# Optimization experiments

Hardware: AMD Instinct MI355X
Metric: run time of the kernel (lower is better)

The kernel has to match this reference:

```python
"""Hybrid interleaved decoder trunk: DEPTH layers, layer i uses token mixer (i mod 3).

Inputs : x (BATCH, SEQ, D_MODEL), mem (BATCH, N_MEM, D_MODEL), plus learned parameters.
Output : (BATCH, SEQ, D_MODEL).

Layer i (sandwich norm, single sub-layer):
  h = RMSNorm_pre(x)
  [mixer columns | memory-query columns | gate z] = h @ W_in      (one combined projection)
  y = silu(z) * concat(mixer_i(...), memory_cross_attention(q_mem))
  x = x + RMSNorm_post(y @ W_out[i])
mixer 0: chunked causal gMLP spatial gating   u * (W_s v + b), 8 groups x 128x128 lower-triangular W_s
mixer 1: short gated convolution               B * conv3(C * h)
mixer 2: gated DeltaNet (chunked WY delta rule) with short causal conv on q/k/v, per-head decay
"""
import math
import jax
import jax.numpy as jnp
from jax import lax

D_MODEL = 1024
BATCH = 4
SEQ = 8192
DEPTH = 4

N_MEM = 256
N_MIXERS = 3
EPS = 1e-6

D_MIX = D_MODEL
XA_HEADS = 4
XA_HEAD_DIM = 128
D_XA = XA_HEADS * XA_HEAD_DIM
D_CAT = D_MIX + D_XA
D_GATE = D_CAT

GM_CHUNK = 128
GM_GROUPS = 8
GM_GROUP_DIM = D_MIX // GM_GROUPS

SC_WIDTH = 3

DN_HEADS = 8
DN_HEAD_DIM = D_MIX // DN_HEADS
DN_CONV = 4
DN_CHUNK = 64

N_LAYERS_A = (DEPTH + 2) // N_MIXERS
N_LAYERS_B = (DEPTH + 1) // N_MIXERS
N_LAYERS_C = DEPTH // N_MIXERS

A_IN = 2 * D_MIX + D_XA + D_GATE
B_IN = 3 * D_MIX + D_XA + D_GATE
C_IN = 3 * D_MIX + 2 * DN_HEADS + D_XA + D_GATE


def rmsnorm(x, w):
    xf = x.astype(jnp.float32)
    y = xf * lax.rsqrt(jnp.mean(xf * xf, axis=-1, keepdims=True) + EPS)
    return (y * w.astype(jnp.float32)).astype(x.dtype)


def layernorm(x, w, b):
    xf = x.astype(jnp.float32)
    xc = xf - jnp.mean(xf, axis=-1, keepdims=True)
    y = xc * lax.rsqrt(jnp.mean(xc * xc, axis=-1, keepdims=True) + EPS)
    return (y * w.astype(jnp.float32) + b.astype(jnp.float32)).astype(x.dtype)


def l2norm(x):
    xf = x.astype(jnp.float32)
    return xf * lax.rsqrt(jnp.sum(xf * xf, axis=-1, keepdims=True) + EPS)


def causal_depthwise_conv(x, w):
    K = w.shape[0]
    S = x.shape[1]
    xp = jnp.pad(x, ((0, 0), (K - 1, 0), (0, 0)))
    y = xp[:, 0:S] * w[0]
    for k in range(1, K):
        y = y + xp[:, k:k + S] * w[k]
    return y


def memory_attention(q, mem_k, mem_v):
    B, S, _ = q.shape
    qh = q.reshape(B, S, XA_HEADS, XA_HEAD_DIM)
    s = jnp.einsum("bshd,bmhd->bhsm", qh, mem_k).astype(jnp.float32) * (XA_HEAD_DIM ** -0.5)
    p = jax.nn.softmax(s, axis=-1).astype(q.dtype)
    o = jnp.einsum("bhsm,bmhd->bshd", p, mem_v)
    return o.reshape(B, S, D_XA)


def chunked_causal_gmlp(u, v, ln_w, ln_b, w_s, b_s):
    B, S, _ = u.shape
    n_chunks = S // GM_CHUNK
    u = jax.nn.gelu(u)
    v = layernorm(jax.nn.gelu(v), ln_w, ln_b)
    vc = v.reshape(B, n_chunks, GM_CHUNK, GM_GROUPS, GM_GROUP_DIM)
    causal = jnp.tril(jnp.ones((GM_CHUNK, GM_CHUNK), dtype=bool))
    ws = jnp.where(causal[None], w_s, jnp.zeros_like(w_s))
    sp = jnp.einsum("gts,bnsgc->bntgc", ws, vc) + b_s.T[:, :, None]
    return u * sp.reshape(B, S, D_MIX)


def chunk_gated_delta_rule(q, k, v, g, beta):
    B, S, H, D = q.shape
    C = DN_CHUNK
    N = S // C

    def to_chunks(t):
        t = t.reshape((B, N, C, H) + t.shape[3:])
        return jnp.moveaxis(t, 3, 1)

    qc, kc, vc = to_chunks(q), to_chunks(k), to_chunks(v)
    gc, bc = to_chunks(g), to_chunks(beta)
    gcum = jnp.cumsum(gc, axis=-1)
    incl = jnp.tril(jnp.ones((C, C), dtype=bool))
    strict = jnp.tril(jnp.ones((C, C), dtype=bool), k=-1)
    decay = jnp.exp(jnp.where(incl, gcum[..., :, None] - gcum[..., None, :], -jnp.inf))
    kb = kc * bc[..., None]
    a_mat = jnp.where(strict, jnp.einsum("bhnid,bhnjd->bhnij", kb, kc) * decay, 0.0)
    eye = jnp.eye(C, dtype=q.dtype)
    t_mat = lax.linalg.triangular_solve(eye + a_mat, jnp.broadcast_to(eye, a_mat.shape),
                                        left_side=True, lower=True, unit_diagonal=True)
    u_c = jnp.einsum("bhnij,bhnjd->bhnid", t_mat, vc * bc[..., None])
    w_c = jnp.einsum("bhnij,bhnjd->bhnid", t_mat, kb * jnp.exp(gcum)[..., None])
    qk = jnp.einsum("bhnid,bhnjd->bhnij", qc, kc) * decay
    q_dec = qc * jnp.exp(gcum)[..., None]
    k_dec = kc * jnp.exp(gcum[..., -1:] - gcum)[..., None]
    g_last = jnp.exp(gcum[..., -1])
    xs = tuple(jnp.moveaxis(t, 2, 0) for t in (q_dec, qk, u_c, w_c, k_dec, g_last))

    def step(state, inp):
        q_i, qk_i, u_i, w_i, k_i, gl_i = inp
        v_new = u_i - jnp.einsum("bhcd,bhde->bhce", w_i, state)
        o_i = (jnp.einsum("bhcd,bhde->bhce", q_i, state)
               + jnp.einsum("bhij,bhje->bhie", qk_i, v_new))
        state = state * gl_i[..., None, None] + jnp.einsum("bhcd,bhce->bhde", k_i, v_new)
        return state, o_i

    state0 = jnp.zeros((B, H, D, D), dtype=q.dtype)
    _, o = lax.scan(step, state0, xs)
    o = jnp.transpose(o, (1, 0, 3, 2, 4))
    return o.reshape(B, S, H, D)


def gated_deltanet(qkv, a, b, conv_w, a_log, dt_bias, o_norm_w):
    B, S, _ = qkv.shape
    dtype = qkv.dtype
    qkv = jax.nn.silu(causal_depthwise_conv(qkv, conv_w))
    q, k, v = jnp.split(qkv, 3, axis=-1)
    shp = (B, S, DN_HEADS, DN_HEAD_DIM)
    q = l2norm(q.reshape(shp)) * (DN_HEAD_DIM ** -0.5)
    k = l2norm(k.reshape(shp))
    v = v.reshape(shp).astype(jnp.float32)
    beta = jax.nn.sigmoid(b.astype(jnp.float32))
    g = -jnp.exp(a_log.astype(jnp.float32)) * jax.nn.softplus(
        a.astype(jnp.float32) + dt_bias.astype(jnp.float32))
    o = chunk_gated_delta_rule(q, k, v, g, beta)
    o = rmsnorm(o, o_norm_w)
    return o.reshape(B, S, D_MIX).astype(dtype)


def branch_a(h, w_in, ln_w, ln_b, w_s, b_s, mem_k, mem_v):
    u, v, qx, z = jnp.split(h @ w_in, [D_MIX, 2 * D_MIX, 2 * D_MIX + D_XA], axis=-1)
    y = chunked_causal_gmlp(u, v, ln_w, ln_b, w_s, b_s)
    return jnp.concatenate([y, memory_attention(qx, mem_k, mem_v)], axis=-1) * jax.nn.silu(z)


def branch_b(h, w_in, conv_w, mem_k, mem_v):
    bg, cg, hv, qx, z = jnp.split(h @ w_in, [D_MIX, 2 * D_MIX, 3 * D_MIX, 3 * D_MIX + D_XA], axis=-1)
    y = bg * causal_depthwise_conv(cg * hv, conv_w)
    return jnp.concatenate([y, memory_attention(qx, mem_k, mem_v)], axis=-1) * jax.nn.silu(z)


def branch_c(h, w_in, conv_w, a_log, dt_bias, o_norm_w, mem_k, mem_v):
    c0 = 3 * D_MIX
    qkv, a, b, qx, z = jnp.split(
        h @ w_in, [c0, c0 + DN_HEADS, c0 + 2 * DN_HEADS, c0 + 2 * DN_HEADS + D_XA], axis=-1)
    y = gated_deltanet(qkv, a, b, conv_w, a_log, dt_bias, o_norm_w)
    return jnp.concatenate([y, memory_attention(qx, mem_k, mem_v)], axis=-1) * jax.nn.silu(z)


def setup_inputs(seed: int = 0) -> dict:
    key = jax.random.key(seed)
    ks = jax.random.split(key, 20)
    f32 = jnp.float32

    def normal(k, shape, scale):
        return jax.random.normal(k, shape, f32) * scale

    def gain(k, shape):
        return 1.0 + 0.02 * jax.random.normal(k, shape, f32)

    a_coef = jax.random.uniform(ks[17], (N_LAYERS_C, DN_HEADS), f32, 1.0, 16.0)
    dt = jnp.exp(jax.random.uniform(ks[18], (N_LAYERS_C, DN_HEADS), f32,
                                    math.log(1e-3), math.log(1e-1)))
    return {
        "x": normal(ks[0], (BATCH, SEQ, D_MODEL), 1.0),
        "mem": normal(ks[1], (BATCH, N_MEM, D_MODEL), 1.0),
        "mem_norm_w": gain(ks[2], (D_MODEL,)),
        "w_mem_kv": normal(ks[3], (D_MODEL, 2 * D_XA), D_MODEL ** -0.5),
        "norm_pre": gain(ks[4], (DEPTH, D_MODEL)),
        "norm_post": gain(ks[5], (DEPTH, D_MODEL)),
        "w_out": normal(ks[6], (DEPTH, D_CAT, D_MODEL), D_CAT ** -0.5),
        "a_w_in": normal(ks[7], (N_LAYERS_A, D_MODEL, A_IN), D_MODEL ** -0.5),
        "a_ln_w": gain(ks[8], (N_LAYERS_A, D_MIX)),
        "a_ln_b": normal(ks[9], (N_LAYERS_A, D_MIX), 0.02),
        "a_w_s": normal(ks[10], (N_LAYERS_A, GM_GROUPS, GM_CHUNK, GM_CHUNK), 0.5 * GM_CHUNK ** -0.5),
        "a_b_s": gain(ks[11], (N_LAYERS_A, GM_GROUPS, GM_CHUNK)),
        "b_w_in": normal(ks[12], (N_LAYERS_B, D_MODEL, B_IN), D_MODEL ** -0.5),
        "b_conv_w": normal(ks[13], (N_LAYERS_B, SC_WIDTH, D_MIX), SC_WIDTH ** -0.5),
        "c_w_in": normal(ks[14], (N_LAYERS_C, D_MODEL, C_IN), D_MODEL ** -0.5),
        "c_conv_w": normal(ks[15], (N_LAYERS_C, DN_CONV, 3 * D_MIX), DN_CONV ** -0.5),
        "c_a_log": jnp.log(a_coef),
        "c_dt_bias": dt + jnp.log(-jnp.expm1(-dt)),
        "c_o_norm_w": gain(ks[16], (N_LAYERS_C, DN_HEAD_DIM)),
    }


def reference(x, mem, mem_norm_w, w_mem_kv, norm_pre, norm_post, w_out,
              a_w_in, a_ln_w, a_ln_b, a_w_s, a_b_s,
              b_w_in, b_conv_w,
              c_w_in, c_conv_w, c_a_log, c_dt_bias, c_o_norm_w):
    B = mem.shape[0]
    mem_k, mem_v = jnp.split(rmsnorm(mem, mem_norm_w) @ w_mem_kv, 2, axis=-1)
    mem_k = mem_k.reshape(B, N_MEM, XA_HEADS, XA_HEAD_DIM)
    mem_v = mem_v.reshape(B, N_MEM, XA_HEADS, XA_HEAD_DIM)
    for i in range(DEPTH):
        kind, j = i % N_MIXERS, i // N_MIXERS
        h = rmsnorm(x, norm_pre[i])
        if kind == 0:
            y = branch_a(h, a_w_in[j], a_ln_w[j], a_ln_b[j], a_w_s[j], a_b_s[j], mem_k, mem_v)
        elif kind == 1:
            y = branch_b(h, b_w_in[j], b_conv_w[j], mem_k, mem_v)
        else:
            y = branch_c(h, c_w_in[j], c_conv_w[j], c_a_log[j], c_dt_bias[j], c_o_norm_w[j],
                         mem_k, mem_v)
        x = x + rmsnorm(y @ w_out[i], norm_post[i])
    return x
```

## Files before the change

### kernel.hip

```cpp
#include <hip/hip_runtime.h>
#include <hip/hip_cooperative_groups.h>
#include <cstdio>
namespace cg = cooperative_groups;

#define DI __device__ __forceinline__
typedef unsigned short bf16_t;
typedef short bf16x8 __attribute__((ext_vector_type(8)));
typedef float f32x4 __attribute__((ext_vector_type(4)));
typedef unsigned u32x4 __attribute__((ext_vector_type(4)));
typedef unsigned u32x2 __attribute__((ext_vector_type(2)));

constexpr int NTOK = 32768;
constexpr float EPS = 1e-6f;
constexpr int LDS_BYTES = 161856;
constexpr int OPS_STRIDE = 73728;

constexpr size_t SZ_W1A = 2560ull * 1024 * 2, SZ_W1B = 3584ull * 1024 * 2, SZ_W1C = 3840ull * 1024 * 2;
constexpr size_t OFF_W1_0 = 0;
constexpr size_t OFF_W1_1 = OFF_W1_0 + SZ_W1A;
constexpr size_t OFF_W1_2 = OFF_W1_1 + SZ_W1B;
constexpr size_t OFF_W1_3 = OFF_W1_2 + SZ_W1C;
constexpr size_t SZ_W2 = 1536ull * 1024 * 2;
constexpr size_t OFF_W2 = OFF_W1_3 + SZ_W1A;
constexpr size_t OFF_WO = OFF_W2 + 4 * SZ_W2;
constexpr size_t OFF_WM = OFF_WO + 4 * SZ_W2;
constexpr size_t OFF_WS = OFF_WM + 2097152;
constexpr size_t OFF_HMEM = OFF_WS + 524288;
constexpr size_t OFF_KIMG = OFF_HMEM + 2097152;
constexpr size_t OFF_VIMG = OFF_KIMG + 1048576;
constexpr size_t OFF_AB = OFF_VIMG + 1048576;
constexpr size_t OFF_SSQ = OFF_AB + 2097152;
constexpr size_t OFF_GL = OFF_SSQ + 1048576;
constexpr size_t OFF_ST = OFF_GL + 65536;
constexpr size_t OFF_STASH = OFF_ST + 2097152;
constexpr size_t OFF_BAR = OFF_STASH + 131072;
constexpr size_t OFF_PRM = OFF_BAR + 65536;
constexpr size_t OFF_H = OFF_PRM + 131072;
constexpr size_t OFF_MIX = OFF_H + 67108864;
constexpr size_t OFF_BIG = OFF_MIX + 100663296;
constexpr size_t BIG_VT = 67108864, BIG_QX = 134217728, BIG_OPS = 117440512;
static_assert(OFF_BIG + 268435456ull <= 536870912ull, "workspace overflow");

struct Params {
  const float *x, *mem, *mem_norm_w, *w_mem_kv, *norm_pre, *norm_post, *w_out, *a_w_in, *a_ln_w, *a_ln_b, *a_w_s, *a_b_s,
      *b_w_in, *b_conv_w, *c_w_in, *c_conv_w, *c_a_log, *c_dt_bias, *c_o_norm_w;
  float* out;
  char* ws;
};

typedef float f32x2 __attribute__((ext_vector_type(2)));
typedef __bf16 bf16x2_t __attribute__((ext_vector_type(2)));
DI unsigned pk2(float lo, float hi) { f32x2 v = {lo, hi}; bf16x2_t b = __builtin_convertvector(v, bf16x2_t); return __builtin_bit_cast(unsigned, b); }
DI float lo2f(unsigned p) { return __uint_as_float(p << 16); }
DI float hi2f(unsigned p) { return __uint_as_float(p & 0xffff0000u); }
DI float bf2f(bf16_t v) { return __uint_as_float(((unsigned)v) << 16); }
DI bf16_t f2bf(float f) { return (bf16_t)(pk2(f, 0.f) & 0xffffu); }
DI int zoff() { int z; asm volatile("s_mov_b32 %0, 0" : "=s"(z)); return z; }
DI int obid() { int r; asm volatile("s_mov_b32 %0, %1" : "=s"(r) : "s"(blockIdx.x)); return r; }
DI int ogrid() { int r; asm volatile("s_mov_b32 %0, %1" : "=s"(r) : "s"(gridDim.x)); return r; }
template <class T> DI T* lp(T* p) { return (T*)((char*)p + zoff()); }
DI int otid() { int t; asm volatile("v_mov_b32 %0, %1" : "=v"(t) : "v"(threadIdx.x)); return t; }
DI float wsum(float v) {
#pragma unroll
  for (int o = 32; o; o >>= 1) v += __shfl_xor(v, o);
  return v;
}
DI float sigmoidf_(float x) { return __builtin_amdgcn_rcpf(1.f + __expf(-x)); }
DI float siluf_(float x) { return x * sigmoidf_(x); }
DI float geluf_(float x) { const float u = 0.7978845608028654f * (x + 0.044715f * x * x * x); return x * sigmoidf_(2.f * u); }
DI f32x4 mfma16(bf16x8 a, bf16x8 b, f32x4 c) { return __builtin_amdgcn_mfma_f32_16x16x32_bf16(a, b, c, 0, 0, 0); }
DI bf16x8 pack8(f32x4 a, f32x4 b) {
  u32x4 p; p[0] = pk2(a[0], a[1]); p[1] = pk2(a[2], a[3]); p[2] = pk2(b[0], b[1]); p[3] = pk2(b[2], b[3]);
  return __builtin_bit_cast(bf16x8, p);
}
DI void unpack8(u32x4 p, float* v) {
#pragma unroll
  for (int i = 0; i < 4; i++) { v[2 * i] = lo2f(p[i]); v[2 * i + 1] = hi2f(p[i]); }
}

#define LAS __attribute__((address_space(3)))
constexpr int G_BM = 256, G_BK = 64, G_HALF = 128, G_HTB = G_HALF * G_BK * 2, G_NXCD = 8, G_WGM = 8;
DI int lds_byte(int r, int c) { const int st = (r >> 4) * 2 + (c >> 5), rr = r & 15, cc = c & 31, ob = rr * 64 + cc * 2; return st * 1024 + (ob ^ (((ob >> 9) & 1) << 5)); }
DI void stage_rc(int b, int& R, int& C) { const int st = b / 1024, sb = b % 1024, swz = sb ^ (((sb >> 9) & 1) << 5); R = (st >> 1) * 16 + swz / 64; C = (st & 1) * 32 + (swz % 64) / 2; }
struct UnitOrder {
  int nM, nN, nwg, G, c;
  DI void init(int M, int N, int G_, int c_) { nM = M / G_BM; nN = N / G_BM; nwg = nM * nN; G = G_; c = c_; }
  DI bool next(int i, int& pm, int& pn) const {
    const long L = (long)i * G + c; if (L >= nwg) return false;
    int wgid = (int)L; { const int q = nwg / G_NXCD, r = nwg % G_NXCD, xcd = wgid % G_NXCD, off = wgid / G_NXCD; wgid = (xcd < r ? xcd * (q + 1) : r * (q + 1) + (xcd - r) * q) + off; }
    const int nig = G_WGM * nN, gid = wgid / nig, fm = gid * G_WGM, gsz = (nM - fm) < G_WGM ? (nM - fm) : G_WGM;
    pm = fm + ((wgid % nig) % gsz); pn = (wgid % nig) / gsz; return true;
  }
};
template <class Epi>
DI void gemm_phase(const bf16_t* __restrict__ A, const bf16_t* __restrict__ Bt, int M, int N, int K, const Epi& epi, char* smem, int asplit = -1, int gG = -1, int gC = 0) {
  const int bx_ = obid(), G_ = ogrid(); (void)bx_; (void)G_;
  A = lp(A);
  Bt = lp(Bt);
  smem += zoff();
  LAS unsigned char* lds = (LAS unsigned char*)smem;
  const int tid = otid(), wid = __builtin_amdgcn_readfirstlane(tid >> 6), lane = tid & 63, wr = wid >> 2, wc = wid & 3, fr = lane & 15, fq = lane >> 4;
  const int nt = K / G_BK;
  unsigned voff[2];
#pragma unroll
  for (int i = 0; i < 2; ++i) { int R, C; stage_rc(tid * 16 + i * 8192, R, C); voff[i] = (unsigned)(R * K + C) * 2u; }
  const size_t kstep = (size_t)(G_BK * 2);
  const size_t hstep = (size_t)G_HALF * K * 2;
  const size_t tstep = 2 * hstep;
  const unsigned ldsw = (unsigned)wid * 1024u;
  const int aoff = lds_byte(wr * 64 + fr, fq * 8), boff = lds_byte(wc * 32 + fr, fq * 8);
#define PG8_SA(b, h) (((b) * 2 + (h)) * G_HTB)
#define PG8_SB(b, h) ((4 + (b) * 2 + (h)) * G_HTB)
#define PG8_STAGE(bufoff, gbase) do { _Pragma("unroll") for (int _i = 0; _i < 2; ++_i) \
    __builtin_amdgcn_global_load_lds((const unsigned*)((const char*)(gbase) + voff[_i]), (LAS unsigned*)(lds + (bufoff) + ldsw + _i * 8192), 16, 0, 0); } while (0)
#define PG8_LDA(dst, b, h) do { _Pragma("unroll") for (int m = 0; m < 4; ++m) _Pragma("unroll") for (int k = 0; k < 2; ++k) dst[m][k] = *(const LAS bf16x8*)(lds + PG8_SA(b, h) + aoff + m * 2048 + k * 1024); } while (0)
#define PG8_LDB(dst, b, h) do { _Pragma("unroll") for (int n = 0; n < 2; ++n) _Pragma("unroll") for (int k = 0; k < 2; ++k) dst[n][k] = *(const LAS bf16x8*)(lds + PG8_SB(b, h) + boff + n * 2048 + k * 1024); } while (0)
#define PG8_MMA(ai, bj, At, Bt_) do { __builtin_amdgcn_s_setprio(1); _Pragma("unroll") for (int m = 0; m < 4; ++m) _Pragma("unroll") for (int n = 0; n < 2; ++n) _Pragma("unroll") for (int k = 0; k < 2; ++k) \
    acc[ai][bj][m][n] = __builtin_amdgcn_mfma_f32_16x16x32_bf16(Bt_[n][k], At[m][k], acc[ai][bj][m][n], 0, 0, 0); __builtin_amdgcn_s_setprio(0); } while (0)
#define PG8_WAIT_V(n) asm volatile("s_waitcnt vmcnt(" #n ")" ::: "memory")
#define PG8_WAIT_L(n) asm volatile("s_waitcnt lgkmcnt(" #n ")" ::: "memory")
#define PG8_BAR __builtin_amdgcn_s_barrier()
#define PG8_SCHED __builtin_amdgcn_sched_barrier(0)
#define PG8_AROW(pm) ((size_t)(asplit < 0 ? (pm) * 256 : (((pm) >> 4) << 13) + asplit + (((pm) & 15) << 8)))
  UnitOrder S; S.init(M, N, gG < 0 ? G_ : gG, gG < 0 ? bx_ : gC);
  int cpm, cpn, npm = 0, npn = 0, ui = 0;
  if (!S.next(0, cpm, cpn)) return;
  f32x4 acc[2][2][4][2];
#pragma unroll
  for (int a = 0; a < 2; ++a)
#pragma unroll
    for (int b = 0; b < 2; ++b)
#pragma unroll
      for (int m = 0; m < 4; ++m)
#pragma unroll
        for (int n = 0; n < 2; ++n) acc[a][b][m][n] = (f32x4){0.f, 0.f, 0.f, 0.f};
  bf16x8 At[4][2], B0[2][2], B1[2][2];
  const char* cA = (const char*)A + PG8_AROW(cpm) * K * 2; const char* cB = (const char*)Bt + (size_t)cpn * tstep;
  PG8_STAGE(PG8_SB(0, 0), cB); PG8_STAGE(PG8_SA(0, 0), cA); PG8_STAGE(PG8_SB(0, 1), cB + hstep); PG8_STAGE(PG8_SA(0, 1), cA + hstep);
  if (wr == 1) PG8_BAR;
  PG8_WAIT_V(4); PG8_BAR;
  PG8_STAGE(PG8_SB(1, 0), cB + kstep); PG8_STAGE(PG8_SA(1, 0), cA + kstep); PG8_STAGE(PG8_SB(1, 1), cB + hstep + kstep);
  PG8_WAIT_V(6); PG8_BAR;
  for (;;) {
    const bool has_next = S.next(ui + 1, npm, npn);
    const char* nA = has_next ? (const char*)A + PG8_AROW(npm) * K * 2 : cA; const char* nB = has_next ? (const char*)Bt + (size_t)npn * tstep : cB;
    for (int t = 0; t < nt; t += 2) {
      const bool last = (t == nt - 2);
      const char* a1 = cA + (size_t)(t + 1) * kstep;
      const char* a2 = last ? nA : cA + (size_t)(t + 2) * kstep; const char* b2 = last ? nB : cB + (size_t)(t + 2) * kstep;
      const char* a3 = a2 + kstep; const char* b3 = b2 + kstep;
      PG8_LDB(B0, 0, 0); PG8_SCHED; PG8_LDA(At, 0, 0); PG8_STAGE(PG8_SA(1, 1), a1 + hstep);
      PG8_WAIT_L(8); PG8_BAR; PG8_WAIT_L(0); PG8_MMA(0, 0, At, B0); PG8_BAR; PG8_SCHED;
      PG8_LDB(B1, 0, 1); PG8_STAGE(PG8_SB(0, 0), b2);
      PG8_BAR; PG8_WAIT_L(0); PG8_MMA(0, 1, At, B1); PG8_BAR;
      PG8_LDA(At, 0, 1); PG8_STAGE(PG8_SA(0, 0), a2);
      PG8_BAR; PG8_WAIT_L(0); PG8_MMA(1, 0, At, B0); PG8_BAR; PG8_SCHED;
      PG8_STAGE(PG8_SB(0, 1), b2 + hstep);
      PG8_WAIT_V(6); PG8_BAR; PG8_MMA(1, 1, At, B1); PG8_BAR;
      PG8_LDB(B0, 1, 0); PG8_SCHED; PG8_LDA(At, 1, 0); PG8_STAGE(PG8_SA(0, 1), a2 + hstep);
      PG8_WAIT_L(8); PG8_BAR; PG8_WAIT_L(0); PG8_MMA(0, 0, At, B0); PG8_BAR; PG8_SCHED;
      PG8_LDB(B1, 1, 1); PG8_STAGE(PG8_SB(1, 0), b3);
      PG8_BAR; PG8_WAIT_L(0); PG8_MMA(0, 1, At, B1); PG8_BAR;
      PG8_LDA(At, 1, 1); PG8_STAGE(PG8_SA(1, 0), a3);
      PG8_BAR; PG8_WAIT_L(0); PG8_MMA(1, 0, At, B0); PG8_BAR; PG8_SCHED;
      PG8_STAGE(PG8_SB(1, 1), b3 + hstep);
      PG8_WAIT_V(6); PG8_BAR; PG8_MMA(1, 1, At, B1); PG8_BAR;
    }
    if constexpr (Epi::PRELOAD) {
#pragma unroll
      for (int ai = 0; ai < 2; ++ai) {
        u32x4 pre[4][2][2];
#pragma unroll
        for (int m = 0; m < 4; ++m)
#pragma unroll
          for (int bj = 0; bj < 2; ++bj)
#pragma unroll
            for (int n = 0; n < 2; ++n)
              pre[m][bj][n] = epi.pre(cpm * 256 + ai * 128 + wr * 64 + m * 16 + fr, cpn * 256 + bj * 128 + wc * 32 + n * 16 + fq * 4);
        __builtin_amdgcn_sched_barrier(0);
#pragma unroll
        for (int m = 0; m < 4; ++m)
#pragma unroll
          for (int bj = 0; bj < 2; ++bj)
#pragma unroll
            for (int n = 0; n < 2; ++n)
              epi.fin(cpm * 256 + ai * 128 + wr * 64 + m * 16 + fr, cpn * 256 + bj * 128 + wc * 32 + n * 16 + fq * 4, acc[ai][bj][m][n], pre[m][bj][n]);
      }
    } else {
#pragma unroll
    for (int ai = 0; ai < 2; ++ai)
#pragma unroll
      for (int m = 0; m < 4; ++m)
#pragma unroll
        for (int bj = 0; bj < 2; ++bj)
#pragma unroll
          for (int n = 0; n < 2; ++n)
            epi(cpm * 256 + ai * 128 + wr * 64 + m * 16 + fr, cpn * 256 + bj * 128 + wc * 32 + n * 16 + fq * 4, acc[ai][bj][m][n]);
    }
    if (!has_next) break;
#pragma unroll
    for (int a = 0; a < 2; ++a)
#pragma unroll
      for (int b = 0; b < 2; ++b)
#pragma unroll
        for (int m = 0; m < 4; ++m)
#pragma unroll
          for (int n = 0; n < 2; ++n) acc[a][b][m][n] = (f32x4){0.f, 0.f, 0.f, 0.f};
    cpm = npm; cpn = npn; cA = nA; cB = nB; ++ui;
  }
  PG8_WAIT_V(0);
  if (wr == 0) PG8_BAR;
  PG8_BAR;
#undef PG8_SA
#undef PG8_SB
#undef PG8_STAGE
#undef PG8_LDA
#undef PG8_LDB
#undef PG8_MMA
#undef PG8_WAIT_V
#undef PG8_WAIT_L
#undef PG8_BAR
#undef PG8_SCHED
#undef PG8_AROW
}

struct EpiMem {
  static constexpr bool PRELOAD = false;
  bf16_t *kimg, *vimg;
  DI void operator()(int row, int col, f32x4 v) const {
    const int b = row >> 8, m = row & 255;
    const int cb = __builtin_amdgcn_readfirstlane(col & ~127);
    if (cb < 512) {
      const int head = col >> 7, d = col & 127;
      const int mt = m >> 4, n = m & 15, ks = d >> 5, jq = (d & 31) >> 3, j = d & 7;
      bf16_t* p = kimg + (size_t)(b * 4 + head) * 32768 + ((mt * 4 + ks) * 64 + jq * 16 + n) * 8 + j;
      *(u32x2*)p = (u32x2){pk2(v[0], v[1]), pk2(v[2], v[3])};
    } else {
      const int c2 = col - 512, head = c2 >> 7, d0 = c2 & 127;
      const int kk = m >> 5, mm = m & 31, j = 4 * (mm >> 4) + (mm & 3), jq = (mm & 15) >> 2;
#pragma unroll
      for (int i = 0; i < 4; i++) {
        const int d = d0 + i, dt = d >> 4, r = d & 15;
        vimg[(size_t)(b * 4 + head) * 32768 + ((dt * 8 + kk) * 64 + jq * 16 + r) * 8 + j] = f2bf(v[i]);
      }
    }
  }
};
struct EpiA1 {
  static constexpr bool PRELOAD = false;
  bf16_t *U, *VT, *QX;
  DI void operator()(int row, int col, f32x4 v) const {
    const int cb = __builtin_amdgcn_readfirstlane(col & ~127);
    if (cb < 1024) {
      *(u32x2*)(U + (size_t)row * 1024 + col) = (u32x2){pk2(geluf_(v[0]), geluf_(v[1])), pk2(geluf_(v[2]), geluf_(v[3]))};
    } else if (cb < 2048) {
      const int c = col - 1024, chunk = row >> 7, s = row & 127;
#pragma unroll
      for (int i = 0; i < 4; i++) VT[(((size_t)chunk * 1024 + c + i) << 7) + s] = f2bf(geluf_(v[i]));
    } else {
      *(u32x2*)(QX + (size_t)row * 512 + (col - 2048)) = (u32x2){pk2(v[0], v[1]), pk2(v[2], v[3])};
    }
  }
};
struct EpiPlain {
  static constexpr bool PRELOAD = false;
  bf16_t* R; int ld;
  DI void operator()(int row, int col, f32x4 v) const { *(u32x2*)(R + (size_t)row * ld + col) = (u32x2){pk2(v[0], v[1]), pk2(v[2], v[3])}; }
};
struct EpiC1 {
  static constexpr bool PRELOAD = false;
  bf16_t* R; float* ab; int hfoff;
  DI void operator()(int row, int col, f32x4 v) const {
    const int cb = __builtin_amdgcn_readfirstlane(col & ~127);
    if (cb < 3584) *(u32x2*)(R + (size_t)row * 3584 + col) = (u32x2){pk2(v[0], v[1]), pk2(v[2], v[3])};
    else if (cb == 3584 && col < 3600) *(f32x4*)(ab + (size_t)(((row >> 12) << 13) + hfoff + (row & 4095)) * 16 + (col - 3584)) = v;
  }
};
struct EpiGate {
  static constexpr bool PRELOAD = true;
  bf16_t* Y; const float* __restrict__ ssq; const float* __restrict__ onw; int isC, col0, hfoff;
  DI int tokof(int row) const { return hfoff < 0 ? row : ((row >> 12) << 13) + hfoff + (row & 4095); }
  DI u32x4 pre(int row, int col) const {
    const int tok = tokof(row), yc = col + col0;
    const u32x2 m = *(const u32x2*)(Y + (size_t)tok * 1536 + yc);
    float q = 0.f;
    if (isC && __builtin_amdgcn_readfirstlane(yc & ~127) < 1024) q = ssq[(size_t)tok * 8 + (yc >> 7)];
    return (u32x4){m[0], m[1], __float_as_uint(q), 0u};
  }
  DI void fin(int row, int col, f32x4 v, u32x4 pr) const {
    const int tok = tokof(row), yc = col + col0;
    float a0 = lo2f(pr[0]), a1 = hi2f(pr[0]), a2 = lo2f(pr[1]), a3 = hi2f(pr[1]);
    if (isC && __builtin_amdgcn_readfirstlane(yc & ~127) < 1024) {
      const float r = rsqrtf(__uint_as_float(pr[2]) * (1.f / 128.f) + EPS);
      const f32x4 w = *(const f32x4*)(onw + (yc & 127));
      a0 *= r * w[0]; a1 *= r * w[1]; a2 *= r * w[2]; a3 *= r * w[3];
    }
    *(u32x2*)(Y + (size_t)tok * 1536 + yc) = (u32x2){pk2(a0 * siluf_(v[0]), a1 * siluf_(v[1])), pk2(a2 * siluf_(v[2]), a3 * siluf_(v[3]))};
  }
  DI void operator()(int row, int col, f32x4 v) const { fin(row, col, v, pre(row, col)); }
};
struct EpiOut {
  static constexpr bool PRELOAD = false;
  bf16_t* O;
  DI void operator()(int row, int col, f32x4 v) const { *(u32x2*)(O + (size_t)row * 1024 + col) = (u32x2){pk2(v[0], v[1]), pk2(v[2], v[3])}; }
};

#define LDS_BAR() do { asm volatile("s_waitcnt lgkmcnt(0)" ::: "memory"); __builtin_amdgcn_s_barrier(); asm volatile("" ::: "memory"); } while (0)
DI void conv_seg(const float* __restrict__ src, int ld, int col0, int ncols, bf16_t* __restrict__ dst, int K, char* smem) {
  const int bx_ = obid(), G_ = ogrid();
  smem += zoff();
  float* tile = (float*)smem;
  const int tid = otid();
  const int ntj = (ncols + 63) >> 6, ntk = K >> 6, nt = ntj * ntk;
  const int jj = tid & 63, k0 = tid >> 6;
  float r[8];
  int t = bx_;
  if (t < nt) {
    const int tj = t % ntj, tk = t / ntj;
    const bool ok = (tj * 64 + jj) < ncols;
#pragma unroll
    for (int i = 0; i < 8; i++) r[i] = ok ? src[(size_t)(tk * 64 + k0 + 8 * i) * ld + col0 + tj * 64 + jj] : 0.f;
  }
  for (; t < nt; t += G_) {
    const int tj = t % ntj, tk = t / ntj;
#pragma unroll
    for (int i = 0; i < 8; i++) tile[(k0 + 8 * i) * 65 + jj] = r[i];
    LDS_BAR();
    if (t + G_ < nt) {
      const int t2 = t + G_, tj2 = t2 % ntj, tk2 = t2 / ntj;
      const bool ok = (tj2 * 64 + jj) < ncols;
#pragma unroll
      for (int i = 0; i < 8; i++) r[i] = ok ? src[(size_t)(tk2 * 64 + k0 + 8 * i) * ld + col0 + tj2 * 64 + jj] : 0.f;
    }
    {
      const int kk2 = (tid & 31) * 2, j2 = tid >> 5;
#pragma unroll
      for (int i = 0; i < 4; i++) {
        const int j = j2 + 16 * i;
        if (tj * 64 + j < ncols) *(unsigned*)(dst + (size_t)(tj * 64 + j) * K + tk * 64 + kk2) = pk2(tile[kk2 * 65 + j], tile[(kk2 + 1) * 65 + j]);
      }
    }
    LDS_BAR();
  }
}

DI void rmsnorm_rows(const float* __restrict__ x, const float* __restrict__ w, bf16_t* __restrict__ h, int nrows) {
  const int bx_ = obid(), G_ = ogrid(); (void)bx_; (void)G_;
  x = lp(x);
  w = lp(w);
  h = lp(h);
  const int lane = otid() & 63, wid = otid() >> 6;
  f32x4 wv[4];
#pragma unroll
  for (int i = 0; i < 4; i++) wv[i] = *(const f32x4*)(w + i * 256 + lane * 4);
  for (int row = bx_ * 8 + wid; row < nrows; row += G_ * 8) {
    f32x4 v[4]; float ss = 0.f;
#pragma unroll
    for (int i = 0; i < 4; i++) { v[i] = *(const f32x4*)(x + (size_t)row * 1024 + i * 256 + lane * 4); ss += v[i][0] * v[i][0] + v[i][1] * v[i][1] + v[i][2] * v[i][2] + v[i][3] * v[i][3]; }
    ss = wsum(ss);
    const float r = rsqrtf(ss * (1.f / 1024.f) + EPS);
#pragma unroll
    for (int i = 0; i < 4; i++)
      *(u32x2*)(h + (size_t)row * 1024 + i * 256 + lane * 4) = (u32x2){pk2(v[i][0] * r * wv[i][0], v[i][1] * r * wv[i][1]), pk2(v[i][2] * r * wv[i][2], v[i][3] * r * wv[i][3])};
  }
}

DI void norm_phase(const bf16_t* __restrict__ O, const float* xin, float* xout, const float* __restrict__ wpost, const float* __restrict__ wpre, bf16_t* __restrict__ h) {
  const int bx_ = obid(), G_ = ogrid(); (void)bx_; (void)G_;
  O = lp(O);
  xin = lp(xin);
  xout = lp(xout);
  wpost = lp(wpost);
  wpre = lp(wpre);
  h = lp(h);
  const int lane = otid() & 63, wid = otid() >> 6;
  f32x4 wp[4], wq[4];
#pragma unroll
  for (int i = 0; i < 4; i++) { wp[i] = *(const f32x4*)(wpost + i * 256 + lane * 4); wq[i] = wpre ? *(const f32x4*)(wpre + i * 256 + lane * 4) : (f32x4){0.f, 0.f, 0.f, 0.f}; }
  for (int row = bx_ * 8 + wid; row < NTOK; row += G_ * 8) {
    f32x4 o[4], xv[4]; float ss = 0.f;
#pragma unroll
    for (int i = 0; i < 4; i++) {
      { const u32x2 ob = *(const u32x2*)(O + (size_t)row * 1024 + i * 256 + lane * 4); o[i] = (f32x4){lo2f(ob[0]), hi2f(ob[0]), lo2f(ob[1]), hi2f(ob[1])}; }
      xv[i] = *(const f32x4*)(xin + (size_t)row * 1024 + i * 256 + lane * 4);
      ss += o[i][0] * o[i][0] + o[i][1] * o[i][1] + o[i][2] * o[i][2] + o[i][3] * o[i][3];
    }
    ss = wsum(ss);
    const float r = rsqrtf(ss * (1.f / 1024.f) + EPS);
    float s2 = 0.f;
#pragma unroll
    for (int i = 0; i < 4; i++) {
#pragma unroll
      for (int j = 0; j < 4; j++) { xv[i][j] += o[i][j] * r * wp[i][j]; s2 += xv[i][j] * xv[i][j]; }
      *(f32x4*)(xout + (size_t)row * 1024 + i * 256 + lane * 4) = xv[i];
    }
    if (wpre) {
      s2 = wsum(s2);
      const float r2 = rsqrtf(s2 * (1.f / 1024.f) + EPS);
#pragma unroll
      for (int i = 0; i < 4; i++)
        *(u32x2*)(h + (size_t)row * 1024 + i * 256 + lane * 4) = (u32x2){pk2(xv[i][0] * r2 * wq[i][0], xv[i][1] * r2 * wq[i][1]), pk2(xv[i][2] * r2 * wq[i][2], xv[i][3] * r2 * wq[i][3])};
    }
  }
}

DI void attn_phase(const bf16_t* __restrict__ Q, int ldq, int hfoff  , int nrows, const bf16_t* __restrict__ Kimg, const bf16_t* __restrict__ Vimg,
                   bf16_t* __restrict__ mix, int bid, int nb, char* smem) {
  const int bx_ = obid(), G_ = ogrid(); (void)bx_; (void)G_;
  Q = lp(Q);
  Kimg = lp(Kimg);
  Vimg = lp(Vimg);
  mix = lp(mix);
  smem += zoff();
  const int tid = otid(), lane = tid & 63, wid = tid >> 6, fr = lane & 15, fq = lane >> 4;
  const int items = (nrows >> 9) * 4;
  for (int it = bid; it < items; it += nb) {
    const int head = it & 3, span = it >> 2, lrow0 = span * 512;
    const int tokb = hfoff < 0 ? lrow0 : ((lrow0 >> 12) << 13) + hfoff + (lrow0 & 4095);
    const int b = tokb >> 13;
    const u32x4* ksrc = (const u32x4*)(Kimg + (size_t)(b * 4 + head) * 32768);
    const u32x4* vsrc = (const u32x4*)(Vimg + (size_t)(b * 4 + head) * 32768);
    {
      u32x4 kr[8], vr[8];
#pragma unroll
      for (int i = 0; i < 8; i++) { kr[i] = ksrc[tid + 512 * i]; vr[i] = vsrc[tid + 512 * i]; }
      __builtin_amdgcn_sched_barrier(0);
#pragma unroll
      for (int i = 0; i < 8; i++) { ((u32x4*)smem)[tid + 512 * i] = kr[i]; ((u32x4*)(smem + 65536))[tid + 512 * i] = vr[i]; }
    }
    __syncthreads();
    for (int qi = 0; qi < 4; qi++) {
      const int lr = lrow0 + qi * 128 + wid * 16;
      bf16x8 qf[4];
#pragma unroll
      for (int ks = 0; ks < 4; ks++) qf[ks] = *(const bf16x8*)(Q + (size_t)(lr + fr) * ldq + head * 128 + ks * 32 + fq * 8);
      f32x4 st[16];
#pragma unroll
      for (int mt = 0; mt < 16; mt++) {
        f32x4 a = (f32x4){0.f, 0.f, 0.f, 0.f};
#pragma unroll
        for (int ks = 0; ks < 4; ks++) a = mfma16(*(const bf16x8*)(smem + ((mt * 4 + ks) * 64 + lane) * 16), qf[ks], a);
        st[mt] = a;
        if (mt & 1) __builtin_amdgcn_sched_barrier(0);
      }
      float mx = -3.0e38f;
#pragma unroll
      for (int mt = 0; mt < 16; mt++)
#pragma unroll
        for (int i = 0; i < 4; i++) mx = fmaxf(mx, st[mt][i]);
      mx = fmaxf(mx, __shfl_xor(mx, 16)); mx = fmaxf(mx, __shfl_xor(mx, 32));
      const float sc = 0.08838834764831845f * 1.4426950408889634f;
      float sum = 0.f;
#pragma unroll
      for (int mt = 0; mt < 16; mt++)
#pragma unroll
        for (int i = 0; i < 4; i++) { const float pz = __builtin_amdgcn_exp2f((st[mt][i] - mx) * sc); st[mt][i] = pz; sum += pz; }
      sum += __shfl_xor(sum, 16); sum += __shfl_xor(sum, 32);
      bf16x8 pf[8];
#pragma unroll
      for (int kk = 0; kk < 8; kk++) pf[kk] = pack8(st[2 * kk], st[2 * kk + 1]);
      const float inv = 1.f / sum;
      bf16_t* op = mix + (size_t)(tokb + (lr - lrow0) + fr) * 1536 + 1024 + head * 128 + fq * 4;
#pragma unroll
      for (int dt = 0; dt < 8; dt++) {
        f32x4 o = (f32x4){0.f, 0.f, 0.f, 0.f};
#pragma unroll
        for (int kk = 0; kk < 8; kk++) o = mfma16(*(const bf16x8*)(smem + 65536 + ((dt * 8 + kk) * 64 + lane) * 16), pf[kk], o);
        *(u32x2*)(op + dt * 16) = (u32x2){pk2(o[0] * inv, o[1] * inv), pk2(o[2] * inv, o[3] * inv)};
        __builtin_amdgcn_sched_barrier(0);
      }
    }
    __syncthreads();
  }
}

DI void gmlp_phase(const bf16_t* __restrict__ U, const bf16_t* __restrict__ VT, const bf16_t* __restrict__ Wsb, const float* __restrict__ ln_w,
                   const float* __restrict__ ln_b, const float* __restrict__ b_s, bf16_t* __restrict__ mix, char* smem) {
  const int bx_ = obid(), G_ = ogrid(); (void)bx_; (void)G_;
  U = lp(U);
  VT = lp(VT);
  Wsb = lp(Wsb);
  ln_w = lp(ln_w);
  ln_b = lp(ln_b);
  b_s = lp(b_s);
  mix = lp(mix);
  smem += zoff();
  float* red = (float*)smem;
  float* stats = (float*)(smem + 32768);
  for (int chunk = bx_; chunk < 256; chunk += G_) {
    const int tid = otid(), lane = tid & 63, wid = tid >> 6, fr = lane & 15, fq = lane >> 4;
    {
      const int s8 = tid & 15, cgp = tid >> 4;
      float sm[8], sq[8];
#pragma unroll
      for (int j = 0; j < 8; j++) { sm[j] = 0.f; sq[j] = 0.f; }
#pragma unroll 8
      for (int cc = 0; cc < 32; cc++) {
        const u32x4 raw = *(const u32x4*)(VT + (((size_t)chunk * 1024 + cgp * 32 + cc) << 7) + s8 * 8);
        float v[8]; unpack8(raw, v);
#pragma unroll
        for (int j = 0; j < 8; j++) { sm[j] += v[j]; sq[j] += v[j] * v[j]; }
      }
#pragma unroll
      for (int j = 0; j < 8; j++) { red[(cgp * 128 + s8 * 8 + j) * 2] = sm[j]; red[(cgp * 128 + s8 * 8 + j) * 2 + 1] = sq[j]; }
    }
    __syncthreads();
    if (tid < 128) {
      float S = 0.f, Q = 0.f;
      for (int g2 = 0; g2 < 32; g2++) { S += red[(g2 * 128 + tid) * 2]; Q += red[(g2 * 128 + tid) * 2 + 1]; }
      const float mean = S * (1.f / 1024.f), var = Q * (1.f / 1024.f) - mean * mean;
      stats[tid * 2] = mean; stats[tid * 2 + 1] = rsqrtf(fmaxf(var, 0.f) + EPS);
    }
    __syncthreads();
    const int g = wid;
    float lwv[8], lbv[8];
#pragma unroll
    for (int ct = 0; ct < 8; ct++) { lwv[ct] = ln_w[g * 128 + 16 * ct + fr]; lbv[ct] = ln_b[g * 128 + 16 * ct + fr]; }
#pragma unroll
    for (int tq = 0; tq < 4; tq++) {
      f32x4 acc[8][2];
#pragma unroll
      for (int ct = 0; ct < 8; ct++)
#pragma unroll
        for (int tt = 0; tt < 2; tt++) acc[ct][tt] = (f32x4){0.f, 0.f, 0.f, 0.f};
#pragma unroll
      for (int ks = 0; ks < 4; ks++) {
        if (ks <= tq) {
          float mean8[8], rstd8[8];
#pragma unroll
          for (int j = 0; j < 8; j++) { mean8[j] = stats[(32 * ks + 8 * fq + j) * 2]; rstd8[j] = stats[(32 * ks + 8 * fq + j) * 2 + 1]; }
          bf16x8 bfr[2];
#pragma unroll
          for (int tt = 0; tt < 2; tt++) bfr[tt] = *(const bf16x8*)(Wsb + ((size_t)g * 128 + 32 * tq + 16 * tt + fr) * 128 + 32 * ks + 8 * fq);
          u32x4 rawv[8];
#pragma unroll
          for (int ct = 0; ct < 8; ct++) rawv[ct] = *(const u32x4*)(VT + (((size_t)chunk * 1024 + g * 128 + 16 * ct + fr) << 7) + 32 * ks + 8 * fq);
#pragma unroll
          for (int ct = 0; ct < 8; ct++) {
            const float lw = lwv[ct], lb = lbv[ct];
            float v[8]; unpack8(rawv[ct], v);
#pragma unroll
            for (int j = 0; j < 8; j++) v[j] = (v[j] - mean8[j]) * rstd8[j] * lw + lb;
            u32x4 pa; pa[0] = pk2(v[0], v[1]); pa[1] = pk2(v[2], v[3]); pa[2] = pk2(v[4], v[5]); pa[3] = pk2(v[6], v[7]);
            const bf16x8 af = __builtin_bit_cast(bf16x8, pa);
#pragma unroll
            for (int tt = 0; tt < 2; tt++) acc[ct][tt] = mfma16(af, bfr[tt], acc[ct][tt]);
            if (ct & 1) __builtin_amdgcn_sched_barrier(0);
          }
        }
      }
#pragma unroll
      for (int tt = 0; tt < 2; tt++) {
        const int t = 32 * tq + 16 * tt + fr;
        const size_t tok = (size_t)chunk * 128 + t;
        const float bs = b_s[g * 128 + t];
        u32x2 uuv[8];
#pragma unroll
        for (int ct = 0; ct < 8; ct++) uuv[ct] = *(const u32x2*)(U + tok * 1024 + g * 128 + 16 * ct + 4 * fq);
#pragma unroll
        for (int ct = 0; ct < 8; ct++) {
          const int col = g * 128 + 16 * ct + 4 * fq;
          const u32x2 uu = uuv[ct];
          const f32x4 a = acc[ct][tt];
          *(u32x2*)(mix + tok * 1536 + col) = (u32x2){pk2(lo2f(uu[0]) * (a[0] + bs), hi2f(uu[0]) * (a[1] + bs)), pk2(lo2f(uu[1]) * (a[2] + bs), hi2f(uu[1]) * (a[3] + bs))};
        }
      }
      __builtin_amdgcn_sched_barrier(0);
    }
    __syncthreads();
  }
}

DI void sconv_phase(const bf16_t* __restrict__ R, const float* __restrict__ cw, bf16_t* __restrict__ mix) {
  const int bx_ = obid(), G_ = ogrid(); (void)bx_; (void)G_;
  R = lp(R);
  cw = lp(cw);
  mix = lp(mix);
  for (int idx = bx_ * 512 + otid(); idx < NTOK * 128; idx += G_ * 512) {
    const int row = idx >> 7, c = (idx & 127) * 8, s = row & 8191;
    float acc[8];
#pragma unroll
    for (int j = 0; j < 8; j++) acc[j] = 0.f;
#pragma unroll
    for (int k = 0; k < 3; k++) {
      if (s - 2 + k >= 0) {
        const size_t r2 = (size_t)(row - 2 + k);
        float a[8], b[8]; unpack8(*(const u32x4*)(R + r2 * 3584 + 1024 + c), a); unpack8(*(const u32x4*)(R + r2 * 3584 + 2048 + c), b);
        const f32x4 w0 = *(const f32x4*)(cw + k * 1024 + c), w1 = *(const f32x4*)(cw + k * 1024 + c + 4);
#pragma unroll
        for (int j = 0; j < 4; j++) { acc[j] += w0[j] * a[j] * b[j]; acc[4 + j] += w1[j] * a[4 + j] * b[4 + j]; }
      }
    }
    float g[8]; unpack8(*(const u32x4*)(R + (size_t)row * 3584 + c), g);
    u32x4 o;
#pragma unroll
    for (int j = 0; j < 4; j++) o[j] = pk2(g[2 * j] * acc[2 * j], g[2 * j + 1] * acc[2 * j + 1]);
    *(u32x4*)(mix + (size_t)row * 1536 + c) = o;
  }
}

constexpr int P_SET = 1024 + 3 * 17408;
constexpr int P_AF = 0, P_SET0 = 16384, P_WB = P_SET0 + 2 * P_SET, P_QK = P_WB + 17408, P_END = P_QK + 9216;
constexpr int P_WL = P_END;
constexpr int XST_OFF = P_END + 2 * 6144;
static_assert(XST_OFF + 64 <= LDS_BYTES, "prep lds");

DI void prep_loadw(const float* __restrict__ cw, int ci, float* wl, int t0, int nth) {
// ... 625 lines not shown
```

Before: 3.405 ms.

## Permute B-tile staging rows so each lane owns eight contiguous output columns

The B operand rows are loaded into LDS in a permuted order, so the two 16-column MFMA output fragments of a lane now cover eight adjacent output columns. All GEMM epilogues switch from 8-byte to 16-byte packed stores and loads, including the gate epilogue's preload of Y. The aim is fewer, wider global memory transactions in the epilogues. Correctness now depends on the row permutation matching the fragment-to-column mapping in every epilogue.

```diff
diff --git a/kernel.hip b/kernel.hip
--- a/kernel.hip
+++ b/kernel.hip
@@ -101,9 +101,10 @@
   LAS unsigned char* lds = (LAS unsigned char*)smem;
   const int tid = otid(), wid = __builtin_amdgcn_readfirstlane(tid >> 6), lane = tid & 63, wr = wid >> 2, wc = wid & 3, fr = lane & 15, fq = lane >> 4;
   const int nt = K / G_BK;
-  unsigned voff[2];
-#pragma unroll
-  for (int i = 0; i < 2; ++i) { int R, C; stage_rc(tid * 16 + i * 8192, R, C); voff[i] = (unsigned)(R * K + C) * 2u; }
+  unsigned voff[2], voffB[2];
+#pragma unroll
+  for (int i = 0; i < 2; ++i) { int R, C; stage_rc(tid * 16 + i * 8192, R, C); const int rho = R & 31, Rb = (R & ~31) + 8 * ((rho & 15) >> 2) + 4 * (rho >> 4) + (rho & 3);
+    voff[i] = (unsigned)(R * K + C) * 2u; voffB[i] = (unsigned)(Rb * K + C) * 2u; }
   const size_t kstep = (size_t)(G_BK * 2);
   const size_t hstep = (size_t)G_HALF * K * 2;
   const size_t tstep = 2 * hstep;
@@ -111,8 +112,10 @@
   const int aoff = lds_byte(wr * 64 + fr, fq * 8), boff = lds_byte(wc * 32 + fr, fq * 8);
 #define PG8_SA(b, h) (((b) * 2 + (h)) * G_HTB)
 #define PG8_SB(b, h) ((4 + (b) * 2 + (h)) * G_HTB)
-#define PG8_STAGE(bufoff, gbase) do { _Pragma("unroll") for (int _i = 0; _i < 2; ++_i) \
-    __builtin_amdgcn_global_load_lds((const unsigned*)((const char*)(gbase) + voff[_i]), (LAS unsigned*)(lds + (bufoff) + ldsw + _i * 8192), 16, 0, 0); } while (0)
+#define PG8_STAGEV(bufoff, gbase, vo) do { _Pragma("unroll") for (int _i = 0; _i < 2; ++_i) \
+    __builtin_amdgcn_global_load_lds((const unsigned*)((const char*)(gbase) + (vo)[_i]), (LAS unsigned*)(lds + (bufoff) + ldsw + _i * 8192), 16, 0, 0); } while (0)
+#define PG8_STAGE(bufoff, gbase) PG8_STAGEV(bufoff, gbase, voff)
+#define PG8_STAGEB(bufoff, gbase) PG8_STAGEV(bufoff, gbase, voffB)
 #define PG8_LDA(dst, b, h) do { _Pragma("unroll") for (int m = 0; m < 4; ++m) _Pragma("unroll") for (int k = 0; k < 2; ++k) dst[m][k] = *(const LAS bf16x8*)(lds + PG8_SA(b, h) + aoff + m * 2048 + k * 1024); } while (0)
 #define PG8_LDB(dst, b, h) do { _Pragma("unroll") for (int n = 0; n < 2; ++n) _Pragma("unroll") for (int k = 0; k < 2; ++k) dst[n][k] = *(const LAS bf16x8*)(lds + PG8_SB(b, h) + boff + n * 2048 + k * 1024); } while (0)
 #define PG8_MMA(ai, bj, At, Bt_) do { __builtin_amdgcn_s_setprio(1); _Pragma("unroll") for (int m = 0; m < 4; ++m) _Pragma("unroll") for (int n = 0; n < 2; ++n) _Pragma("unroll") for (int k = 0; k < 2; ++k) \
@@ -136,10 +139,10 @@
         for (int n = 0; n < 2; ++n) acc[a][b][m][n] = (f32x4){0.f, 0.f, 0.f, 0.f};
   bf16x8 At[4][2], B0[2][2], B1[2][2];
   const char* cA = (const char*)A + PG8_AROW(cpm) * K * 2; const char* cB = (const char*)Bt + (size_t)cpn * tstep;
-  PG8_STAGE(PG8_SB(0, 0), cB); PG8_STAGE(PG8_SA(0, 0), cA); PG8_STAGE(PG8_SB(0, 1), cB + hstep); PG8_STAGE(PG8_SA(0, 1), cA + hstep);
+  PG8_STAGEB(PG8_SB(0, 0), cB); PG8_STAGE(PG8_SA(0, 0), cA); PG8_STAGEB(PG8_SB(0, 1), cB + hstep); PG8_STAGE(PG8_SA(0, 1), cA + hstep);
   if (wr == 1) PG8_BAR;
   PG8_WAIT_V(4); PG8_BAR;
-  PG8_STAGE(PG8_SB(1, 0), cB + kstep); PG8_STAGE(PG8_SA(1, 0), cA + kstep); PG8_STAGE(PG8_SB(1, 1), cB + hstep + kstep);
+  PG8_STAGEB(PG8_SB(1, 0), cB + kstep); PG8_STAGE(PG8_SA(1, 0), cA + kstep); PG8_STAGEB(PG8_SB(1, 1), cB + hstep + kstep);
   PG8_WAIT_V(6); PG8_BAR;
   for (;;) {
     const bool has_next = S.next(ui + 1, npm, npn);
@@ -151,51 +154,45 @@
       const char* a3 = a2 + kstep; const char* b3 = b2 + kstep;
       PG8_LDB(B0, 0, 0); PG8_SCHED; PG8_LDA(At, 0, 0); PG8_STAGE(PG8_SA(1, 1), a1 + hstep);
       PG8_WAIT_L(8); PG8_BAR; PG8_WAIT_L(0); PG8_MMA(0, 0, At, B0); PG8_BAR; PG8_SCHED;
-      PG8_LDB(B1, 0, 1); PG8_STAGE(PG8_SB(0, 0), b2);
+      PG8_LDB(B1, 0, 1); PG8_STAGEB(PG8_SB(0, 0), b2);
       PG8_BAR; PG8_WAIT_L(0); PG8_MMA(0, 1, At, B1); PG8_BAR;
       PG8_LDA(At, 0, 1); PG8_STAGE(PG8_SA(0, 0), a2);
       PG8_BAR; PG8_WAIT_L(0); PG8_MMA(1, 0, At, B0); PG8_BAR; PG8_SCHED;
-      PG8_STAGE(PG8_SB(0, 1), b2 + hstep);
+      PG8_STAGEB(PG8_SB(0, 1), b2 + hstep);
       PG8_WAIT_V(6); PG8_BAR; PG8_MMA(1, 1, At, B1); PG8_BAR;
       PG8_LDB(B0, 1, 0); PG8_SCHED; PG8_LDA(At, 1, 0); PG8_STAGE(PG8_SA(0, 1), a2 + hstep);
       PG8_WAIT_L(8); PG8_BAR; PG8_WAIT_L(0); PG8_MMA(0, 0, At, B0); PG8_BAR; PG8_SCHED;
-      PG8_LDB(B1, 1, 1); PG8_STAGE(PG8_SB(1, 0), b3);
+      PG8_LDB(B1, 1, 1); PG8_STAGEB(PG8_SB(1, 0), b3);
       PG8_BAR; PG8_WAIT_L(0); PG8_MMA(0, 1, At, B1); PG8_BAR;
       PG8_LDA(At, 1, 1); PG8_STAGE(PG8_SA(1, 0), a3);
       PG8_BAR; PG8_WAIT_L(0); PG8_MMA(1, 0, At, B0); PG8_BAR; PG8_SCHED;
-      PG8_STAGE(PG8_SB(1, 1), b3 + hstep);
+      PG8_STAGEB(PG8_SB(1, 1), b3 + hstep);
       PG8_WAIT_V(6); PG8_BAR; PG8_MMA(1, 1, At, B1); PG8_BAR;
     }
     if constexpr (Epi::PRELOAD) {
 #pragma unroll
       for (int ai = 0; ai < 2; ++ai) {
-        u32x4 pre[4][2][2];
+        u32x4 pre[4][2]; float prq[4][2];
 #pragma unroll
         for (int m = 0; m < 4; ++m)
 #pragma unroll
           for (int bj = 0; bj < 2; ++bj)
-#pragma unroll
-            for (int n = 0; n < 2; ++n)
-              pre[m][bj][n] = epi.pre(cpm * 256 + ai * 128 + wr * 64 + m * 16 + fr, cpn * 256 + bj * 128 + wc * 32 + n * 16 + fq * 4);
+            pre[m][bj] = epi.pre(cpm * 256 + ai * 128 + wr * 64 + m * 16 + fr, cpn * 256 + bj * 128 + wc * 32 + fq * 8, prq[m][bj]);
         __builtin_amdgcn_sched_barrier(0);
 #pragma unroll
         for (int m = 0; m < 4; ++m)
 #pragma unroll
           for (int bj = 0; bj < 2; ++bj)
-#pragma unroll
-            for (int n = 0; n < 2; ++n)
-              epi.fin(cpm * 256 + ai * 128 + wr * 64 + m * 16 + fr, cpn * 256 + bj * 128 + wc * 32 + n * 16 + fq * 4, acc[ai][bj][m][n], pre[m][bj][n]);
+            epi.fin(cpm * 256 + ai * 128 + wr * 64 + m * 16 + fr, cpn * 256 + bj * 128 + wc * 32 + fq * 8, acc[ai][bj][m][0], acc[ai][bj][m][1], pre[m][bj], prq[m][bj]);
       }
     } else {
 #pragma unroll
-    for (int ai = 0; ai < 2; ++ai)
-#pragma unroll
-      for (int m = 0; m < 4; ++m)
-#pragma unroll
-        for (int bj = 0; bj < 2; ++bj)
-#pragma unroll
-          for (int n = 0; n < 2; ++n)
-            epi(cpm * 256 + ai * 128 + wr * 64 + m * 16 + fr, cpn * 256 + bj * 128 + wc * 32 + n * 16 + fq * 4, acc[ai][bj][m][n]);
+      for (int ai = 0; ai < 2; ++ai)
+#pragma unroll
+        for (int m = 0; m < 4; ++m)
+#pragma unroll
+          for (int bj = 0; bj < 2; ++bj)
+            epi(cpm * 256 + ai * 128 + wr * 64 + m * 16 + fr, cpn * 256 + bj * 128 + wc * 32 + fq * 8, acc[ai][bj][m][0], acc[ai][bj][m][1]);
     }
     if (!has_next) break;
 #pragma unroll
@@ -214,6 +211,8 @@
 #undef PG8_SA
 #undef PG8_SB
 #undef PG8_STAGE
+#undef PG8_STAGEB
+#undef PG8_STAGEV
 #undef PG8_LDA
 #undef PG8_LDB
 #undef PG8_MMA
@@ -224,24 +223,24 @@
 #undef PG8_AROW
 }
 
+DI u32x4 pk8(f32x4 a, f32x4 b) { return (u32x4){pk2(a[0], a[1]), pk2(a[2], a[3]), pk2(b[0], b[1]), pk2(b[2], b[3])}; }
 struct EpiMem {
   static constexpr bool PRELOAD = false;
   bf16_t *kimg, *vimg;
-  DI void operator()(int row, int col, f32x4 v) const {
+  DI void operator()(int row, int col, f32x4 v0, f32x4 v1) const {
     const int b = row >> 8, m = row & 255;
     const int cb = __builtin_amdgcn_readfirstlane(col & ~127);
     if (cb < 512) {
       const int head = col >> 7, d = col & 127;
-      const int mt = m >> 4, n = m & 15, ks = d >> 5, jq = (d & 31) >> 3, j = d & 7;
-      bf16_t* p = kimg + (size_t)(b * 4 + head) * 32768 + ((mt * 4 + ks) * 64 + jq * 16 + n) * 8 + j;
-      *(u32x2*)p = (u32x2){pk2(v[0], v[1]), pk2(v[2], v[3])};
+      const int mt = m >> 4, n = m & 15, ks = d >> 5, jq = (d & 31) >> 3;
+      *(u32x4*)(kimg + (size_t)(b * 4 + head) * 32768 + ((mt * 4 + ks) * 64 + jq * 16 + n) * 8) = pk8(v0, v1);
     } else {
       const int c2 = col - 512, head = c2 >> 7, d0 = c2 & 127;
       const int kk = m >> 5, mm = m & 31, j = 4 * (mm >> 4) + (mm & 3), jq = (mm & 15) >> 2;
 #pragma unroll
-      for (int i = 0; i < 4; i++) {
+      for (int i = 0; i < 8; i++) {
         const int d = d0 + i, dt = d >> 4, r = d & 15;
-        vimg[(size_t)(b * 4 + head) * 32768 + ((dt * 8 + kk) * 64 + jq * 16 + r) * 8 + j] = f2bf(v[i]);
+        vimg[(size_t)(b * 4 + head) * 32768 + ((dt * 8 + kk) * 64 + jq * 16 + r) * 8 + j] = f2bf(i < 4 ? v0[i & 3] : v1[i & 3]);
       }
     }
   }
@@ -249,60 +248,69 @@
 struct EpiA1 {
   static constexpr bool PRELOAD = false;
   bf16_t *U, *VT, *QX;
-  DI void operator()(int row, int col, f32x4 v) const {
+  DI void operator()(int row, int col, f32x4 v0, f32x4 v1) const {
     const int cb = __builtin_amdgcn_readfirstlane(col & ~127);
-    if (cb < 1024) {
-      *(u32x2*)(U + (size_t)row * 1024 + col) = (u32x2){pk2(geluf_(v[0]), geluf_(v[1])), pk2(geluf_(v[2]), geluf_(v[3]))};
-    } else if (cb < 2048) {
-      const int c = col - 1024, chunk = row >> 7, s = row & 127;
-#pragma unroll
-      for (int i = 0; i < 4; i++) VT[(((size_t)chunk * 1024 + c + i) << 7) + s] = f2bf(geluf_(v[i]));
+    if (cb < 2048) {
+#pragma unroll
+      for (int i = 0; i < 4; i++) { v0[i] = geluf_(v0[i]); v1[i] = geluf_(v1[i]); }
+      if (cb < 1024) {
+        *(u32x4*)(U + (size_t)row * 1024 + col) = pk8(v0, v1);
+      } else {
+        const int c = col - 1024, chunk = row >> 7, s = row & 127;
+#pragma unroll
+        for (int i = 0; i < 8; i++) VT[(((size_t)chunk * 1024 + c + i) << 7) + s] = f2bf(i < 4 ? v0[i & 3] : v1[i & 3]);
+      }
     } else {
-      *(u32x2*)(QX + (size_t)row * 512 + (col - 2048)) = (u32x2){pk2(v[0], v[1]), pk2(v[2], v[3])};
+      *(u32x4*)(QX + (size_t)row * 512 + (col - 2048)) = pk8(v0, v1);
     }
   }
 };
 struct EpiPlain {
   static constexpr bool PRELOAD = false;
   bf16_t* R; int ld;
-  DI void operator()(int row, int col, f32x4 v) const { *(u32x2*)(R + (size_t)row * ld + col) = (u32x2){pk2(v[0], v[1]), pk2(v[2], v[3])}; }
+  DI void operator()(int row, int col, f32x4 v0, f32x4 v1) const { *(u32x4*)(R + (size_t)row * ld + col) = pk8(v0, v1); }
 };
 struct EpiC1 {
   static constexpr bool PRELOAD = false;
   bf16_t* R; float* ab; int hfoff;
-  DI void operator()(int row, int col, f32x4 v) const {
+  DI void operator()(int row, int col, f32x4 v0, f32x4 v1) const {
     const int cb = __builtin_amdgcn_readfirstlane(col & ~127);
-    if (cb < 3584) *(u32x2*)(R + (size_t)row * 3584 + col) = (u32x2){pk2(v[0], v[1]), pk2(v[2], v[3])};
-    else if (cb == 3584 && col < 3600) *(f32x4*)(ab + (size_t)(((row >> 12) << 13) + hfoff + (row & 4095)) * 16 + (col - 3584)) = v;
+    if (cb < 3584) *(u32x4*)(R + (size_t)row * 3584 + col) = pk8(v0, v1);
+    else if (cb == 3584 && col < 3600) {
+      float* p = ab + (size_t)(((row >> 12) << 13) + hfoff + (row & 4095)) * 16 + (col - 3584);
+      *(f32x4*)p = v0; *(f32x4*)(p + 4) = v1;
+    }
   }
 };
 struct EpiGate {
   static constexpr bool PRELOAD = true;
   bf16_t* Y; const float* __restrict__ ssq; const float* __restrict__ onw; int isC, col0, hfoff;
   DI int tokof(int row) const { return hfoff < 0 ? row : ((row >> 12) << 13) + hfoff + (row & 4095); }
-  DI u32x4 pre(int row, int col) const {
+  DI u32x4 pre(int row, int col, float& q) const {
     const int tok = tokof(row), yc = col + col0;
-    const u32x2 m = *(const u32x2*)(Y + (size_t)tok * 1536 + yc);
-    float q = 0.f;
+    q = 0.f;
     if (isC && __builtin_amdgcn_readfirstlane(yc & ~127) < 1024) q = ssq[(size_t)tok * 8 + (yc >> 7)];
-    return (u32x4){m[0], m[1], __float_as_uint(q), 0u};
-  }
-  DI void fin(int row, int col, f32x4 v, u32x4 pr) const {
+    return *(const u32x4*)(Y + (size_t)tok * 1536 + yc);
+  }
+  DI void fin(int row, int col, f32x4 v0, f32x4 v1, u32x4 pr, float q) const {
     const int tok = tokof(row), yc = col + col0;
-    float a0 = lo2f(pr[0]), a1 = hi2f(pr[0]), a2 = lo2f(pr[1]), a3 = hi2f(pr[1]);
+    float a[8]; unpack8(pr, a);
     if (isC && __builtin_amdgcn_readfirstlane(yc & ~127) < 1024) {
-      const float r = rsqrtf(__uint_as_float(pr[2]) * (1.f / 128.f) + EPS);
-      const f32x4 w = *(const f32x4*)(onw + (yc & 127));
-      a0 *= r * w[0]; a1 *= r * w[1]; a2 *= r * w[2]; a3 *= r * w[3];
-    }
-    *(u32x2*)(Y + (size_t)tok * 1536 + yc) = (u32x2){pk2(a0 * siluf_(v[0]), a1 * siluf_(v[1])), pk2(a2 * siluf_(v[2]), a3 * siluf_(v[3]))};
-  }
-  DI void operator()(int row, int col, f32x4 v) const { fin(row, col, v, pre(row, col)); }
+      const float r = rsqrtf(q * (1.f / 128.f) + EPS);
+      const f32x4 w0 = *(const f32x4*)(onw + (yc & 127)), w1 = *(const f32x4*)(onw + (yc & 127) + 4);
+#pragma unroll
+      for (int i = 0; i < 4; i++) { a[i] *= r * w0[i]; a[4 + i] *= r * w1[i]; }
+    }
+    f32x4 o0, o1;
+#pragma unroll
+    for (int i = 0; i < 4; i++) { o0[i] = a[i] * siluf_(v0[i]); o1[i] = a[4 + i] * siluf_(v1[i]); }
+    *(u32x4*)(Y + (size_t)tok * 1536 + yc) = pk8(o0, o1);
+  }
 };
 struct EpiOut {
   static constexpr bool PRELOAD = false;
   bf16_t* O;
-  DI void operator()(int row, int col, f32x4 v) const { *(u32x2*)(O + (size_t)row * 1024 + col) = (u32x2){pk2(v[0], v[1]), pk2(v[2], v[3])}; }
+  DI void operator()(int row, int col, f32x4 v0, f32x4 v1) const { *(u32x4*)(O + (size_t)row * 1024 + col) = pk8(v0, v1); }
 };
 
 #define LDS_BAR() do { asm volatile("s_waitcnt lgkmcnt(0)" ::: "memory"); __builtin_amdgcn_s_barrier(); asm volatile("" ::: "memory"); } while (0)
```

After: 3.279 ms. -3.7%, faster.
